# Performance work log

Hardware: AMD Instinct MI355X
Metric: run time of the kernel (lower is better)

Reference implementation:

```python
"""Two-layer hybrid streaming-encoder trunk (interleaved token mixers, macaron SwiGLU channel mixer).

Layer i uses token mixer (i mod 2): 0 -> S5-style diagonal complex state-space layer (MIMO per channel group,
ZOH discretisation, associative scan over positions); 1 -> stick-breaking attention (no softmax, no positional
encoding, strictly causal, QK-norm). Each layer: x += 1/2 FFN1(norm x); x += mixer(norm x); x += 1/2 FFN2(norm x).

Inputs: x (BATCH, SEQ, D_MODEL) float32 plus per-layer parameters (stacked along a leading layer axis).
Output: (BATCH, SEQ, D_MODEL).
"""
import math
import jax, jax.numpy as jnp
from jax import lax

D_MODEL = 2048
BATCH = 4
SEQ = 4096
DEPTH = 2

CHUNK = 64
N_MIXERS = 2
N_A = (DEPTH + 1) // 2
N_B = DEPTH // 2
S5_GROUP = 16
S5_GROUPS = D_MODEL // S5_GROUP
S5_STATE = 64
S5_DT_MIN = 0.001
S5_DT_MAX = 0.1
SB_HEAD_DIM = 128
SB_HEADS = D_MODEL // SB_HEAD_DIM
Q_BLOCK = 128
D_FF = 5632
FFN_RES = 0.5
EPS = 1e-6


def rmsnorm(x, g):
    xf = x.astype(jnp.float32)
    y = xf * lax.rsqrt(jnp.mean(xf * xf, axis=-1, keepdims=True) + EPS)
    return (y * g.astype(jnp.float32)).astype(x.dtype)


def swiglu(h, w_gate, w_up, w_down):
    return (jax.nn.silu(h @ w_gate) * (h @ w_up)) @ w_down


def _complex_scan_combine(left, right):
    a1r, a1i, b1r, b1i = left
    a2r, a2i, b2r, b2i = right
    return (a2r * a1r - a2i * a1i,
            a2r * a1i + a2i * a1r,
            a2r * b1r - a2i * b1i + b2r,
            a2r * b1i + a2i * b1r + b2i)


def s5_mixer(h, w_in, lam_re, lam_im, log_dt, b_re, b_im, c_re, c_im, d_skip, w_glu, b_glu, w_out):
    """h: (B, L, D). Groups of 16 channels each drive a 64-dim complex diagonal state."""
    f32 = jnp.float32
    bsz, seq, _ = h.shape
    n_chunks = seq // CHUNK
    u = (h @ w_in).astype(f32)
    dt = jnp.exp(log_dt.astype(f32))[:, None]
    lr = jnp.minimum(lam_re.astype(f32), -1e-4)
    li = lam_im.astype(f32)
    mag = jnp.exp(lr * dt)
    ab_re = mag * jnp.cos(li * dt)
    ab_im = mag * jnp.sin(li * dt)
    den = lr * lr + li * li
    n_re = ab_re - 1.0
    f_re = (n_re * lr + ab_im * li) / den
    f_im = (ab_im * lr - n_re * li) / den
    br = b_re.astype(f32)
    bi = b_im.astype(f32)
    bb_re = f_re[..., None] * br - f_im[..., None] * bi
    bb_im = f_re[..., None] * bi + f_im[..., None] * br
    cr = c_re.astype(f32)
    ci = c_im.astype(f32)

    uc = u.reshape(bsz, n_chunks, CHUNK, S5_GROUPS, S5_GROUP).transpose(1, 0, 2, 3, 4)
    a_re = jnp.broadcast_to(ab_re, (bsz, CHUNK, S5_GROUPS, S5_STATE))
    a_im = jnp.broadcast_to(ab_im, (bsz, CHUNK, S5_GROUPS, S5_STATE))

    def chunk_step(carry, u_chunk):
        s_re0, s_im0 = carry
        bu_re = jnp.einsum('bcgh,gph->bcgp', u_chunk, bb_re)
        bu_im = jnp.einsum('bcgh,gph->bcgp', u_chunk, bb_im)
        bu_re = bu_re.at[:, 0].add(ab_re * s_re0 - ab_im * s_im0)
        bu_im = bu_im.at[:, 0].add(ab_re * s_im0 + ab_im * s_re0)
        _, _, s_re, s_im = lax.associative_scan(_complex_scan_combine, (a_re, a_im, bu_re, bu_im), axis=1)
        y = jnp.einsum('bcgp,ghp->bcgh', s_re, cr) - jnp.einsum('bcgp,ghp->bcgh', s_im, ci)
        return (s_re[:, -1], s_im[:, -1]), y

    s0 = jnp.zeros((bsz, S5_GROUPS, S5_STATE), f32)
    _, yc = lax.scan(chunk_step, (s0, s0), uc)
    y = yc.transpose(1, 0, 2, 3, 4).reshape(bsz, seq, S5_GROUPS * S5_GROUP)
    y = y + d_skip.astype(f32) * u
    y = jax.nn.gelu(y).astype(h.dtype)
    y = y * jax.nn.sigmoid(y @ w_glu + b_glu)
    return y @ w_out


def stick_breaking_mixer(h, w_qkv, g_q, g_k, w_o):
    """Strictly causal stick-breaking attention swept in 128-query blocks."""
    f32 = jnp.float32
    bsz, seq, _ = h.shape
    qkv = (h @ w_qkv).reshape(bsz, seq, 3, SB_HEADS, SB_HEAD_DIM)
    q = rmsnorm(qkv[:, :, 0], g_q).transpose(0, 2, 1, 3)
    k = rmsnorm(qkv[:, :, 1], g_k).transpose(0, 2, 1, 3)
    v = qkv[:, :, 2].transpose(0, 2, 1, 3)
    scale = 1.0 / math.sqrt(SB_HEAD_DIM)
    outs = []
    for blk in range(seq // Q_BLOCK):
        q0 = blk * Q_BLOCK
        kv_len = q0 + Q_BLOCK
        qb = q[:, :, q0:kv_len].astype(f32)
        kb = k[:, :, :kv_len].astype(f32)
        vb = v[:, :, :kv_len]
        z = jnp.einsum('bhqd,bhkd->bhqk', qb, kb) * scale
        t_idx = q0 + jnp.arange(Q_BLOCK)[:, None]
        s_idx = jnp.arange(kv_len)[None, :]
        past = s_idx < t_idx
        log_beta = jax.nn.log_sigmoid(z)
        log_keep = jnp.where(past, jax.nn.log_sigmoid(-z), 0.0)
        log_stick = lax.cumsum(log_keep, axis=3, reverse=True) - log_keep
        w = jnp.where(past, jnp.exp(log_beta + log_stick), 0.0)
        outs.append(jnp.einsum('bhqk,bhkd->bhqd', w.astype(v.dtype), vb))
    o = jnp.concatenate(outs, axis=2)
    o = o.transpose(0, 2, 1, 3).reshape(bsz, seq, SB_HEADS * SB_HEAD_DIM)
    return o @ w_o


def setup_inputs(seed: int = 0) -> dict:
    key = jax.random.key(seed)
    ks = iter(jax.random.split(key, 40))
    f32 = jnp.float32
    D, F = D_MODEL, D_FF
    G, H, P = S5_GROUPS, S5_GROUP, S5_STATE

    def nrm(shape, scale):
        return jax.random.normal(next(ks), shape, f32) * scale

    def gain(shape):
        return jnp.ones(shape, f32) + 0.02 * jax.random.normal(next(ks), shape, f32)

    x = jax.random.normal(next(ks), (BATCH, SEQ, D), f32)
    norm_ffn1 = gain((DEPTH, D))
    ffn1_w_gate = nrm((DEPTH, D, F), D ** -0.5)
    ffn1_w_up = nrm((DEPTH, D, F), D ** -0.5)
    ffn1_w_down = nrm((DEPTH, F, D), F ** -0.5)
    norm_mix = gain((DEPTH, D))
    s5_w_in = nrm((N_A, D, G * H), D ** -0.5)
    s5_lam_re = -0.5 + 0.01 * jax.random.normal(next(ks), (N_A, G, P), f32)
    s5_lam_im = math.pi * jnp.arange(P, dtype=f32)[None, None, :] + 0.01 * jax.random.normal(next(ks), (N_A, G, P), f32)
    s5_log_dt = jax.random.uniform(next(ks), (N_A, G), f32, math.log(S5_DT_MIN), math.log(S5_DT_MAX))
    s5_b_re = nrm((N_A, G, P, H), (2 * H) ** -0.5)
    s5_b_im = nrm((N_A, G, P, H), (2 * H) ** -0.5)
    s5_c_re = nrm((N_A, G, H, P), P ** -0.5)
    s5_c_im = nrm((N_A, G, H, P), P ** -0.5)
    s5_d = nrm((N_A, G * H), 1.0)
    s5_w_glu = nrm((N_A, G * H, G * H), (G * H) ** -0.5)
    s5_b_glu = nrm((N_A, G * H), 0.01)
    s5_w_out = nrm((N_A, G * H, D), (G * H) ** -0.5)
    sb_w_qkv = nrm((N_B, D, 3 * SB_HEADS * SB_HEAD_DIM), D ** -0.5)
    sb_g_q = gain((N_B, SB_HEAD_DIM))
    sb_g_k = gain((N_B, SB_HEAD_DIM))
    sb_w_o = nrm((N_B, SB_HEADS * SB_HEAD_DIM, D), (SB_HEADS * SB_HEAD_DIM) ** -0.5)
    norm_ffn2 = gain((DEPTH, D))
    ffn2_w_gate = nrm((DEPTH, D, F), D ** -0.5)
    ffn2_w_up = nrm((DEPTH, D, F), D ** -0.5)
    ffn2_w_down = nrm((DEPTH, F, D), F ** -0.5)
    return {
        "x": x,
        "norm_ffn1": norm_ffn1, "ffn1_w_gate": ffn1_w_gate, "ffn1_w_up": ffn1_w_up, "ffn1_w_down": ffn1_w_down,
        "norm_mix": norm_mix,
        "s5_w_in": s5_w_in, "s5_lam_re": s5_lam_re, "s5_lam_im": s5_lam_im, "s5_log_dt": s5_log_dt,
        "s5_b_re": s5_b_re, "s5_b_im": s5_b_im, "s5_c_re": s5_c_re, "s5_c_im": s5_c_im, "s5_d": s5_d,
        "s5_w_glu": s5_w_glu, "s5_b_glu": s5_b_glu, "s5_w_out": s5_w_out,
        "sb_w_qkv": sb_w_qkv, "sb_g_q": sb_g_q, "sb_g_k": sb_g_k, "sb_w_o": sb_w_o,
        "norm_ffn2": norm_ffn2, "ffn2_w_gate": ffn2_w_gate, "ffn2_w_up": ffn2_w_up, "ffn2_w_down": ffn2_w_down,
    }


def reference(x, norm_ffn1, ffn1_w_gate, ffn1_w_up, ffn1_w_down, norm_mix,
              s5_w_in, s5_lam_re, s5_lam_im, s5_log_dt, s5_b_re, s5_b_im, s5_c_re, s5_c_im, s5_d,
              s5_w_glu, s5_b_glu, s5_w_out,
              sb_w_qkv, sb_g_q, sb_g_k, sb_w_o,
              norm_ffn2, ffn2_w_gate, ffn2_w_up, ffn2_w_down):
    for i in range(DEPTH):
        h = rmsnorm(x, norm_ffn1[i])
        x = x + FFN_RES * swiglu(h, ffn1_w_gate[i], ffn1_w_up[i], ffn1_w_down[i])
        h = rmsnorm(x, norm_mix[i])
        j = i // N_MIXERS
        if i % N_MIXERS == 0:
            x = x + s5_mixer(h, s5_w_in[j], s5_lam_re[j], s5_lam_im[j], s5_log_dt[j],
                             s5_b_re[j], s5_b_im[j], s5_c_re[j], s5_c_im[j], s5_d[j],
                             s5_w_glu[j], s5_b_glu[j], s5_w_out[j])
        else:
            x = x + stick_breaking_mixer(h, sb_w_qkv[j], sb_g_q[j], sb_g_k[j], sb_w_o[j])
        h = rmsnorm(x, norm_ffn2[i])
        x = x + FFN_RES * swiglu(h, ffn2_w_gate[i], ffn2_w_up[i], ffn2_w_down[i])
    return x
```

## Files before the change

kernel.hip:

```cpp
#include <hip/hip_runtime.h>
#include <hip/hip_cooperative_groups.h>
#include <cstdio>
#include <cstdint>
namespace cg = cooperative_groups;
#ifndef MK_MULTI
#define MK_MULTI 0
#endif
namespace pg8 {
#define PG8_LAS __attribute__((address_space(3)))
typedef unsigned short bf16_t;
typedef short bf16x8 __attribute__((ext_vector_type(8)));
typedef float f32x4 __attribute__((ext_vector_type(4)));
typedef unsigned u32x4 __attribute__((ext_vector_type(4)));
constexpr int BM = 256, BK = 64, HALF = 128, HTB = HALF * BK * 2  , STAGE_BYTES = 8 * HTB, NXCD = 8, WGM = 8;

__host__ __device__ __forceinline__ int lds_byte(int r, int c) { const int st = (r >> 4) * 2 + (c >> 5), rr = r & 15, cc = c & 31, ob = rr * 64 + cc * 2; return st * 1024 + (ob ^ (((ob >> 9) & 1) << 5)); }
__host__ __device__ __forceinline__ void stage_rc(int b, int& R, int& C) { const int st = b / 1024, sb = b % 1024, swz = sb ^ (((sb >> 9) & 1) << 5); R = (st >> 1) * 16 + swz / 64; C = (st & 1) * 32 + (swz % 64) / 2; }
__host__ __device__ __forceinline__ int perm32(int rho) { const int n = rho >> 4, i = rho & 15; return 8 * (i >> 2) + 4 * n + (i & 3); }

struct Unit { int pm, pn; };
struct Gemm { const bf16_t* A; const bf16_t* Bt; int M, N, K; };

struct StaticOrder {
    int nM, nN, nwg, G, c, wgm;
// ... 503 lines not shown
    LAS unsigned char* sbuf = lds + wave * 16384 + 4096;
    const float* U = (const float*)(P.ws + WS_BIG); const f32x2* E = (const f32x2*)(P.ws + WS_E); bf16* Y = (bf16*)(P.ws + WS_T1);
    const int fr = lane & 15, fq = lane >> 4;
    for (int task = gw; task < BATCH * S5G * NQ; task += NGW) {
        const int g = task % S5G, b = (task / S5G) % BATCH, q = task / (S5G * BATCH);
        float are, aim; f32x2 bb[16]; s5_setup(P, g, lane, are, aim, bb);
        float aqr = are, aqi = aim;
#pragma unroll
        for (int i = 0; i < 10; ++i) { const float nr = aqr * aqr - aqi * aqi, ni = 2.0f * aqr * aqi; aqr = nr; aqi = ni; }
        float sre = 0.f, sim = 0.f;
        for (int q2 = 0; q2 < q; ++q2) { const f32x2 e = E[((size_t)(b * NQ + q2) * S5G + g) * S5P + lane];
            const float nr = fmaf(aqr, sre, fmaf(-aqi, sim, e.x)), ni = fmaf(aqr, sim, fmaf(aqi, sre, e.y)); sre = nr; sim = ni; }
        bf16x8 ac[4];
#pragma unroll
        for (int ks = 0; ks < 4; ++ks) { const f32x4 cr = *(const f32x4*)(P.in[I_CRE] + (size_t)(g * S5H + fr) * S5P + 16 * ks + 4 * fq), ci = *(const f32x4*)(P.in[I_CIM] + (size_t)(g * S5H + fr) * S5P + 16 * ks + 4 * fq);
            v4u w; w.x = pk_bf16(cr.x, -ci.x); w.y = pk_bf16(cr.y, -ci.y); w.z = pk_bf16(cr.z, -ci.z); w.w = pk_bf16(cr.w, -ci.w); ac[ks] = __builtin_bit_cast(bf16x8, w); }
        const f32x4 dsk = *(const f32x4*)(P.in[I_DSK] + g * S5H + 4 * fq);
        f32x4 pre[4]; s5_load_u(U, b * SEQ + q * QLEN, g, lane, pre);
#pragma unroll 1
        for (int c = 0; c < CPQ; ++c) {
            const int row0 = b * SEQ + q * QLEN + c * CHUNK;
            s5_put_u(ubuf, lane, pre);
            s5_load_u(U, b * SEQ + q * QLEN + (c + 1 < CPQ ? c + 1 : c) * CHUNK, g, lane, pre);
#pragma unroll 1
            for (int half = 0; half < 2; ++half) {
#pragma unroll 2
                for (int tt = 0; tt < 32; tt += 4) s5_step4<true>(ubuf + (half * 32 + tt) * 16, bb, are, aim, sre, sim, sbuf + tt * 272 + 4 * lane);
                LDS_WAIT();
#pragma unroll
                for (int tile = 0; tile < 2; ++tile) { f32x4 acc = {0.f, 0.f, 0.f, 0.f};
#pragma unroll
                    for (int ks = 0; ks < 4; ++ks) { const bf16x8 sb = *(const LAS bf16x8*)(sbuf + (tile * 16 + fr) * 272 + 64 * ks + 16 * fq);
                        acc = __builtin_amdgcn_mfma_f32_16x16x32_bf16(ac[ks], sb, acc, 0, 0, 0); }
                    const int t = half * 32 + tile * 16 + fr;
                    const f32x4 uu = *(const LAS f32x4*)(ubuf + t * 16 + 4 * fq);
                    v2u w; w.x = pk_bf16(gelu_tanh(acc[0] + dsk[0] * uu[0]), gelu_tanh(acc[1] + dsk[1] * uu[1])); w.y = pk_bf16(gelu_tanh(acc[2] + dsk[2] * uu[2]), gelu_tanh(acc[3] + dsk[3] * uu[3]));
                    *(v2u*)(Y + (size_t)(row0 + t) * D + g * S5H + 4 * fq) = w; }
                LDS_WAIT();
            }
        }
    }
}


constexpr int S5W = 17920, S5_UB = 0, S5_BU = 2048, S5_PLANE = 64 * 80, S5_SB = S5_BU + 2 * S5_PLANE;
static_assert(S5_SB + 16 * 272 <= S5W, "S5 LDS map");
__device__ __forceinline__ void s5_disc(const Params& P, int g, int p, float& are, float& aim, float& fre, float& fim) {
    const float dt = expf(P.in[I_LDT][g]);
    const float lr = fminf(P.in[I_LRE][g * S5P + p], -1e-4f), li = P.in[I_LIM][g * S5P + p];
    const float mag = expf(lr * dt); float sn, cs; sincos_acc(li * dt, sn, cs);
    are = mag * cs; aim = mag * sn;
    const float den = lr * lr + li * li, nre = are - 1.0f;
    fre = (nre * lr + aim * li) / den; fim = (aim * lr - nre * li) / den;
}
__device__ __forceinline__ void s5_bops(const Params& P, int g, int fr, int fq, bf16x8 (&bop)[8]) {
    const int hq = fq & 1; const bool live = fq < 2;
#pragma unroll
    for (int pb = 0; pb < 4; ++pb) { const int p = 16 * pb + fr;
        float are, aim, fre, fim; s5_disc(P, g, p, are, aim, fre, fim);
        const f32x4* br = (const f32x4*)(P.in[I_BRE] + (size_t)(g * S5P + p) * S5H + 8 * hq); const f32x4* bi = (const f32x4*)(P.in[I_BIM] + (size_t)(g * S5P + p) * S5H + 8 * hq);
        const f32x4 r0 = br[0], r1 = br[1], i0 = bi[0], i1 = bi[1];
        float re[8], im[8];
#pragma unroll
        for (int e = 0; e < 4; ++e) { re[e] = fre * r0[e] - fim * i0[e]; im[e] = fre * i0[e] + fim * r0[e]; re[4 + e] = fre * r1[e] - fim * i1[e]; im[4 + e] = fre * i1[e] + fim * r1[e]; }
        v4u wr, wi; wr.x = pk_bf16(re[0], re[1]); wr.y = pk_bf16(re[2], re[3]); wr.z = pk_bf16(re[4], re[5]); wr.w = pk_bf16(re[6], re[7]);
        wi.x = pk_bf16(im[0], im[1]); wi.y = pk_bf16(im[2], im[3]); wi.z = pk_bf16(im[4], im[5]); wi.w = pk_bf16(im[6], im[7]);
        if (!live) { wr = (v4u){0u, 0u, 0u, 0u}; wi = wr; }
        bop[2 * pb] = __builtin_bit_cast(bf16x8, wr); bop[2 * pb + 1] = __builtin_bit_cast(bf16x8, wi); }
}
__device__ __forceinline__ void s5_load_ub(const bf16* U, int row0, int g, int lane, v4u (&pre)[2]) {
    const v4u* src = (const v4u*)(U + (size_t)(row0 + lane) * D + g * S5H); pre[0] = src[0]; pre[1] = src[1];
}
__device__ __forceinline__ void s5_put_ub(LAS unsigned char* ub, int lane, const v4u (&pre)[2]) {
    *(LAS v4u*)(ub + lane * 32) = pre[0]; *(LAS v4u*)(ub + lane * 32 + 16) = pre[1];
    LDS_WAIT();
}
__device__ __forceinline__ void s5_put_u_bf16(LAS unsigned char* ub, int lane, const f32x4 (&pre)[4]) {
    v4u a, b; a.x = pk_bf16(pre[0].x, pre[0].y); a.y = pk_bf16(pre[0].z, pre[0].w); a.z = pk_bf16(pre[1].x, pre[1].y); a.w = pk_bf16(pre[1].z, pre[1].w);
    b.x = pk_bf16(pre[2].x, pre[2].y); b.y = pk_bf16(pre[2].z, pre[2].w); b.z = pk_bf16(pre[3].x, pre[3].y); b.w = pk_bf16(pre[3].z, pre[3].w);
    *(LAS v4u*)(ub + lane * 32) = a; *(LAS v4u*)(ub + lane * 32 + 16) = b;
    LDS_WAIT();
}
__device__ __forceinline__ void s5_bu16(LAS unsigned char* wl, int t0, int fr, int fq, const bf16x8 (&bop)[8]) {
    v4u araw = *(const LAS v4u*)(wl + S5_UB + (t0 + fr) * 32 + 16 * (fq & 1)); if (fq >= 2) araw = (v4u){0u, 0u, 0u, 0u};
    const bf16x8 af = __builtin_bit_cast(bf16x8, araw);
    f32x4 acc[8];
#pragma unroll
    for (int nt = 0; nt < 8; ++nt) { acc[nt] = (f32x4){0.f, 0.f, 0.f, 0.f};
        acc[nt] = __builtin_amdgcn_mfma_f32_16x16x32_bf16(af, bop[nt], acc[nt], 0, 0, 0); }
    asm volatile("s_nop 15\n\ts_nop 15" : "+v"(acc[0]), "+v"(acc[1]), "+v"(acc[2]), "+v"(acc[3]), "+v"(acc[4]), "+v"(acc[5]), "+v"(acc[6]), "+v"(acc[7]) :: "memory");
#pragma unroll
    for (int nt = 0; nt < 8; ++nt) *(LAS f32x4*)(wl + S5_BU + (nt & 1) * S5_PLANE + (16 * (nt >> 1) + fr) * 80 + 16 * fq) = acc[nt];
    asm volatile("" :: "v"(af));
    LDS_WAIT();
}
template <bool STORE>
__device__ __forceinline__ void s5_scan16(LAS unsigned char* wl, int lane, float are, float aim, float& sre, float& sim) {
    f32x4 re4[4], im4[4];
#pragma unroll
    for (int q = 0; q < 4; ++q) { re4[q] = *(const LAS f32x4*)(wl + S5_BU + lane * 80 + 16 * q); im4[q] = *(const LAS f32x4*)(wl + S5_BU + S5_PLANE + lane * 80 + 16 * q); }
#pragma unroll
    for (int q = 0; q < 4; ++q)
#pragma unroll
        for (int e = 0; e < 4; ++e) { const float nre = fmaf(are, sre, fmaf(-aim, sim, re4[q][e])), nim = fmaf(are, sim, fmaf(aim, sre, im4[q][e])); sre = nre; sim = nim;
            if (STORE) *(LAS unsigned*)(wl + S5_SB + (4 * q + e) * 272 + 4 * lane) = pk_bf16(sre, sim); }
    LDS_WAIT();
}
__device__ __forceinline__ void s5_pass_a2(const Params& P, LAS unsigned char* lds, int gw, int NGW, int wave, int lane) {
    LAS unsigned char* wl = lds + wave * S5W;
    const bf16* U = (const bf16*)(P.ws + WS_BIG); f32x2* E = (f32x2*)(P.ws + WS_E);
    const int fr = lane & 15, fq = lane >> 4;
    for (int task = gw; task < BATCH * S5G * (NQ - 1); task += NGW) {
        const int g = task % S5G, b = (task / S5G) % BATCH, q = task / (S5G * BATCH);
        float are, aim, fre, fim; s5_disc(P, g, lane, are, aim, fre, fim);
        bf16x8 bop[8]; s5_bops(P, g, fr, fq, bop);
        float sre = 0.f, sim = 0.f;
        v4u pre[2]; s5_load_ub(U, b * SEQ + q * QLEN, g, lane, pre);
#pragma unroll 1
        for (int c = 0; c < CPQ; ++c) {
            s5_put_ub(wl + S5_UB, lane, pre);
            s5_load_ub(U, b * SEQ + q * QLEN + (c + 1 < CPQ ? c + 1 : c) * CHUNK, g, lane, pre);
#pragma unroll 1
            for (int blk = 0; blk < 4; ++blk) { s5_bu16(wl, 16 * blk, fr, fq, bop); s5_scan16<false>(wl, lane, are, aim, sre, sim); }
        }
        E[((size_t)(b * NQ + q) * S5G + g) * S5P + lane] = (f32x2){sre, sim};
    }
}
__device__ __forceinline__ void s5_pass_b2(const Params& P, LAS unsigned char* lds, int gw, int NGW, int wave, int lane) {
    LAS unsigned char* wl = lds + wave * S5W;
    const bf16* U = (const bf16*)(P.ws + WS_BIG); const f32x2* E = (const f32x2*)(P.ws + WS_E); bf16* Y = (bf16*)(P.ws + WS_T1);
    const int fr = lane & 15, fq = lane >> 4;
    for (int task = gw; task < BATCH * S5G * NQ; task += NGW) {
        const int g = task % S5G, b = (task / S5G) % BATCH, q = task / (S5G * BATCH);
        float are, aim, fre, fim; s5_disc(P, g, lane, are, aim, fre, fim);
        bf16x8 bop[8]; s5_bops(P, g, fr, fq, bop);
        float aqr = are, aqi = aim;
#pragma unroll
        for (int i = 0; i < 10; ++i) { const float nr = aqr * aqr - aqi * aqi, ni = 2.0f * aqr * aqi; aqr = nr; aqi = ni; }
        float sre = 0.f, sim = 0.f;
        for (int q2 = 0; q2 < q; ++q2) { const f32x2 e = E[((size_t)(b * NQ + q2) * S5G + g) * S5P + lane];
            const float nr = fmaf(aqr, sre, fmaf(-aqi, sim, e.x)), ni = fmaf(aqr, sim, fmaf(aqi, sre, e.y)); sre = nr; sim = ni; }
        bf16x8 ac[4];
#pragma unroll
        for (int ks = 0; ks < 4; ++ks) { const f32x4 cr = *(const f32x4*)(P.in[I_CRE] + (size_t)(g * S5H + fr) * S5P + 16 * ks + 4 * fq), ci = *(const f32x4*)(P.in[I_CIM] + (size_t)(g * S5H + fr) * S5P + 16 * ks + 4 * fq);
            v4u w; w.x = pk_bf16(cr.x, -ci.x); w.y = pk_bf16(cr.y, -ci.y); w.z = pk_bf16(cr.z, -ci.z); w.w = pk_bf16(cr.w, -ci.w); ac[ks] = __builtin_bit_cast(bf16x8, w); }
        const f32x4 dsk = *(const f32x4*)(P.in[I_DSK] + g * S5H + 4 * fq);
        v4u pre[2]; s5_load_ub(U, b * SEQ + q * QLEN, g, lane, pre);
#pragma unroll 1
        for (int c = 0; c < CPQ; ++c) {
            const int row0 = b * SEQ + q * QLEN + c * CHUNK;
            s5_put_ub(wl + S5_UB, lane, pre);
            s5_load_ub(U, b * SEQ + q * QLEN + (c + 1 < CPQ ? c + 1 : c) * CHUNK, g, lane, pre);
#pragma unroll 1
            for (int blk = 0; blk < 4; ++blk) {
                s5_bu16(wl, 16 * blk, fr, fq, bop);
                s5_scan16<true>(wl, lane, are, aim, sre, sim);
                f32x4 acc = {0.f, 0.f, 0.f, 0.f};
#pragma unroll
                for (int ks = 0; ks < 4; ++ks) { const bf16x8 sb = *(const LAS bf16x8*)(wl + S5_SB + fr * 272 + 64 * ks + 16 * fq);
                    acc = __builtin_amdgcn_mfma_f32_16x16x32_bf16(ac[ks], sb, acc, 0, 0, 0); }
                asm volatile("s_nop 15" : "+v"(acc) :: "memory");
                const int t = 16 * blk + fr;
                const v2u ur = *(const LAS v2u*)(wl + S5_UB + t * 32 + 8 * fq);
                const float u0 = bf_lo(ur.x), u1 = bf_hi(ur.x), u2 = bf_lo(ur.y), u3 = bf_hi(ur.y);
                v2u w; w.x = pk_bf16(gelu_tanh(acc[0] + dsk[0] * u0), gelu_tanh(acc[1] + dsk[1] * u1)); w.y = pk_bf16(gelu_tanh(acc[2] + dsk[2] * u2), gelu_tanh(acc[3] + dsk[3] * u3));
                *(v2u*)(Y + (size_t)(row0 + t) * D + g * S5H + 4 * fq) = w;
                LDS_WAIT();
            }
        }
    }
}

__device__ __forceinline__ void sb_prep(const Params& P, LAS unsigned char* lds, int gw, int NGW, int wave, int lane) {
    bf16* QKV = (bf16*)(P.ws + WS_BIG); bf16* Vt = (bf16*)(P.ws + WS_T1);
    for (int task = gw; task < 2 * M; task += NGW) {
        const int m = task >> 1, which = task & 1;
        bf16* ptr = QKV + (size_t)m * NQKV + which * D + (lane >> 2) * HD + (lane & 3) * 32;
        const float* gain = P.in[which ? I_GK : I_GQ] + (lane & 3) * 32;
        v4u raw[4]; float v[32]; float ss = 0.f;
#pragma unroll
        for (int q = 0; q < 4; ++q) raw[q] = ((const v4u*)ptr)[q];
#pragma unroll
        for (int q = 0; q < 4; ++q)
#pragma unroll
            for (int e = 0; e < 4; ++e) { const unsigned w = raw[q][e]; v[8 * q + 2 * e] = bf_lo(w); v[8 * q + 2 * e + 1] = bf_hi(w); }
#pragma unroll
        for (int i = 0; i < 32; ++i) ss += v[i] * v[i];
        ss += __shfl_xor(ss, 1); ss += __shfl_xor(ss, 2);
        float rstd = 1.0f / sqrtf(ss * (1.f / HD) + EPS); if (!which) rstd *= 0.08838834764831845f;
#pragma unroll
        for (int q = 0; q < 4; ++q) { const f32x4 g0 = *(const f32x4*)(gain + 8 * q), g1 = *(const f32x4*)(gain + 8 * q + 4);
            v4u w; w.x = pk_bf16(v[8 * q] * rstd * g0.x, v[8 * q + 1] * rstd * g0.y); w.y = pk_bf16(v[8 * q + 2] * rstd * g0.z, v[8 * q + 3] * rstd * g0.w);
            w.z = pk_bf16(v[8 * q + 4] * rstd * g1.x, v[8 * q + 5] * rstd * g1.y); w.w = pk_bf16(v[8 * q + 6] * rstd * g1.z, v[8 * q + 7] * rstd * g1.w);
            ((v4u*)ptr)[q] = w; }
    }
    LAS unsigned char* tile = lds + wave * 16384;
    for (int task = gw; task < BATCH * NH * (SEQ / 32); task += NGW) {
        const int tb = task % (SEQ / 32), hh = (task / (SEQ / 32)) % NH, b = task / ((SEQ / 32) * NH);
#pragma unroll
        for (int i = 0; i < 8; ++i) { const int id = i * 64 + lane, tok = id >> 4, c = id & 15;
            const v4u x = *(const v4u*)(QKV + (size_t)(b * SEQ + tb * 32 + tok) * NQKV + 2 * D + hh * HD + c * 8);
            *(LAS v4u*)(tile + tok * 272 + c * 16) = x; }
        LDS_WAIT();
#pragma unroll
        for (int i = 0; i < 8; ++i) { const int id = i * 64 + lane, d = id >> 2, c = id & 3;
            unsigned short e[8];
#pragma unroll
            for (int j = 0; j < 8; ++j) e[j] = *(const LAS unsigned short*)(tile + (c * 8 + j) * 272 + d * 2);
            v4u w; w.x = e[0] | ((unsigned)e[1] << 16); w.y = e[2] | ((unsigned)e[3] << 16); w.z = e[4] | ((unsigned)e[5] << 16); w.w = e[6] | ((unsigned)e[7] << 16);
            *(v4u*)(Vt + ((size_t)((b * NH + hh) * HD + d)) * SEQ + tb * 32 + c * 8) = w; }
        LDS_WAIT();
    }
}
#define MFMA32(a, b, c) __builtin_amdgcn_mfma_f32_32x32x16_bf16((a), (b), (c), 0, 0, 0)
constexpr int AT_KSTR = 272, AT_VSTR = 72, AT_KBYTES = 32 * AT_KSTR, AT_WAVE_BYTES = AT_KBYTES + 128 * AT_VSTR;
__device__ __forceinline__ void sb_attn(const Params& P, LAS unsigned char* lds, int gw, int NGW, int wave, int lane) {
    const bf16* QKV = (const bf16*)(P.ws + WS_BIG); const bf16* Vt = (const bf16*)(P.ws + WS_T1); bf16* O = (bf16*)(P.ws + WS_T2);
    const int r = lane & 31, h = lane >> 5;
    LAS unsigned char* kbuf = lds + wave * AT_WAVE_BYTES; LAS unsigned char* vbuf = kbuf + AT_KBYTES;
    const int krow_l = lane >> 4, kc = lane & 15, vrow_l = lane >> 2, vc = lane & 3;
    for (int task = gw; task < BATCH * NH * (SEQ / 32); task += NGW) {
        const int qb = task % (SEQ / 32), hh = (task / (SEQ / 32)) % NH, b = task / ((SEQ / 32) * NH);
        const int q0 = 32 * qb, tq = q0 + r;
        const bf16* qrow = QKV + (size_t)(b * SEQ + q0 + r) * NQKV + hh * HD + 8 * h;
        bf16x8 qf[8];
#pragma unroll
        for (int s = 0; s < 8; ++s) qf[s] = *(const bf16x8*)(qrow + 16 * s);
        f32x16 o[4];
#pragma unroll
        for (int dt = 0; dt < 4; ++dt)
#pragma unroll
            for (int i = 0; i < 16; ++i) o[dt][i] = 0.f;
        float R = 0.f;
        const char* kbase = (const char*)(QKV + (size_t)(b * SEQ) * NQKV + D + hh * HD);
        const char* vbase = (const char*)(Vt + ((size_t)((b * NH + hh) * HD)) * SEQ);
        unsigned koff = (unsigned)(krow_l * NQKV + 8 * kc) * 2u, voff = (unsigned)(vrow_l * SEQ + 8 * vc) * 2u;
        asm volatile("" : "+v"(koff), "+v"(voff));
        v4u kraw[8], vraw[8];
#pragma unroll
        for (int i = 0; i < 8; ++i) { kraw[i] = *(const v4u*)(kbase + (size_t)(32 * qb + 4 * i) * (NQKV * 2) + koff); vraw[i] = *(const v4u*)(vbase + (size_t)(16 * i * SEQ + 32 * qb) * 2 + voff); }
        for (int kt = qb; kt >= 0; --kt) {
            const int k0 = 32 * kt;
#pragma unroll
            for (int i = 0; i < 8; ++i) { *(LAS v4u*)(kbuf + (4 * i + krow_l) * AT_KSTR + 16 * kc) = kraw[i];
                LAS v2u* vd = (LAS v2u*)(vbuf + (16 * i + vrow_l) * AT_VSTR + 16 * vc); vd[0] = (v2u){vraw[i].x, vraw[i].y}; vd[1] = (v2u){vraw[i].z, vraw[i].w}; }
            LDS_WAIT();
            { const int kn = kt > 0 ? kt - 1 : 0;
#pragma unroll
              for (int i = 0; i < 8; ++i) { kraw[i] = *(const v4u*)(kbase + (size_t)(32 * kn + 4 * i) * (NQKV * 2) + koff); vraw[i] = *(const v4u*)(vbase + (size_t)(16 * i * SEQ + 32 * kn) * 2 + voff); } }
            f32x16 x;
#pragma unroll
            for (int i = 0; i < 16; ++i) x[i] = 0.f;
#pragma unroll
            for (int s = 0; s < 8; ++s) { const bf16x8 kf = *(const LAS bf16x8*)(kbuf + r * AT_KSTR + 32 * s + 16 * h); x = MFMA32(kf, qf[s], x); }
            asm volatile("s_nop 7" ::: "memory");
            float lk[16], lb[16];
#pragma unroll
            for (int i = 0; i < 16; ++i) { const float z = x[i];
                const float sp = fmaxf(z, 0.f) + __builtin_amdgcn_logf(1.0f + __builtin_amdgcn_exp2f(-fabsf(z)));
                const int key = k0 + (i & 3) + 8 * (i >> 2) + 4 * h;
                lk[i] = (key < tq) ? -sp : 0.f; lb[i] = z - sp; }
            float gs[4], gp[4], e0[4], e1[4], e2[4];
#pragma unroll
            for (int g = 0; g < 4; ++g) { e2[g] = lk[4 * g + 3]; e1[g] = e2[g] + lk[4 * g + 2]; e0[g] = e1[g] + lk[4 * g + 1]; gs[g] = e0[g] + lk[4 * g]; gp[g] = __shfl_xor(gs[g], 32); }
            const float T0 = gs[0] + gp[0], T1 = gs[1] + gp[1], T2 = gs[2] + gp[2], T3 = gs[3] + gp[3];
            float base[4]; base[3] = R; base[2] = R + T3; base[1] = base[2] + T2; base[0] = base[1] + T1;
            const float total = (base[0] - R) + T0;
            float w[16];
#pragma unroll
            for (int g = 0; g < 4; ++g) { const float bg = base[g] + (h == 0 ? gp[g] : 0.f);
                const float s0 = bg + e0[g], s1 = bg + e1[g], s2 = bg + e2[g], s3 = bg;
                const int key = k0 + 8 * g + 4 * h;
                w[4 * g + 0] = (key + 0 < tq) ? __builtin_amdgcn_exp2f(lb[4 * g + 0] + s0) : 0.f;
                w[4 * g + 1] = (key + 1 < tq) ? __builtin_amdgcn_exp2f(lb[4 * g + 1] + s1) : 0.f;
                w[4 * g + 2] = (key + 2 < tq) ? __builtin_amdgcn_exp2f(lb[4 * g + 2] + s2) : 0.f;
                w[4 * g + 3] = (key + 3 < tq) ? __builtin_amdgcn_exp2f(lb[4 * g + 3] + s3) : 0.f; }
            R += total;
#pragma unroll
            for (int s = 0; s < 2; ++s) { v4u pw; pw.x = pk_bf16(w[8 * s], w[8 * s + 1]); pw.y = pk_bf16(w[8 * s + 2], w[8 * s + 3]); pw.z = pk_bf16(w[8 * s + 4], w[8 * s + 5]); pw.w = pk_bf16(w[8 * s + 6], w[8 * s + 7]);
                const bf16x8 xs = __builtin_bit_cast(bf16x8, pw);
#pragma unroll
                for (int dt = 0; dt < 4; ++dt) { const LAS unsigned char* vp = vbuf + (32 * dt + r) * AT_VSTR + 32 * s + 8 * h; const v2u lo = *(const LAS v2u*)vp, hi = *(const LAS v2u*)(vp + 16);
                    v4u pv; pv.x = lo.x; pv.y = lo.y; pv.z = hi.x; pv.w = hi.y;
                    o[dt] = MFMA32(__builtin_bit_cast(bf16x8, pv), xs, o[dt]); } }
            LDS_WAIT();
            if (__ballot(R > -152.0f) == 0ull) break;
        }
        asm volatile("s_nop 15" ::: "memory");
        bf16* orow = O + (size_t)(b * SEQ + q0 + r) * D + hh * HD + 4 * h;
#pragma unroll
        for (int dt = 0; dt < 4; ++dt)
#pragma unroll
            for (int g = 0; g < 4; ++g) { v2u w2; w2.x = pk_bf16(o[dt][4 * g], o[dt][4 * g + 1]); w2.y = pk_bf16(o[dt][4 * g + 2], o[dt][4 * g + 3]); *(v2u*)(orow + 32 * dt + 8 * g) = w2; }
    }
}

#define XB_TMO      128
#define XB_XCNT(j)  (256  + 64 * (j))
#define XB_XSUB(j)  (1280 + 64 * (j))
#define XB_XGEN(j)  (2304 + 64 * (j))
#define XB_TOP      3328
#define XB_TOPGEN   3392
#define XCD_BAR_WORDS 3456
#define XB_SPIN_CAP (1u << 18)

__device__ __forceinline__ unsigned xb_ld(unsigned* p)              { return __hip_atomic_load(p, __ATOMIC_RELAXED, __HIP_MEMORY_SCOPE_AGENT); }
__device__ __forceinline__ unsigned xb_add(unsigned* p, unsigned v) { return __hip_atomic_fetch_add(p, v, __ATOMIC_RELAXED, __HIP_MEMORY_SCOPE_AGENT); }
__device__ __forceinline__ unsigned xb_xcc_id() { return (unsigned)__builtin_amdgcn_s_getreg((3 << 11) | 20) & 0xFu; }
#define XB_SPIN(cond, bar) do { unsigned _sp = 0; while (cond) { __builtin_amdgcn_s_sleep(1); \
    if ((++_sp & 255u) == 0u) { if (xb_ld(&(bar)[XB_TMO])) break; if (_sp > XB_SPIN_CAP) { atomicAdd(&(bar)[XB_TMO], 1u); break; } } } } while (0)

struct XcdBarrier {
    unsigned* bar; unsigned x;
    volatile LAS unsigned* st;
};

__device__ __forceinline__ XcdBarrier xcd_barrier_post(unsigned* bar, volatile LAS unsigned* st) {
    XcdBarrier b; b.bar = bar; b.x = xb_xcc_id(); b.st = st;
    if (threadIdx.x == 0) (void)xb_add(&bar[XB_XCNT(b.x)], 1u);
    return b;
}
__device__ __forceinline__ void xcd_barrier_complete(unsigned* bar, unsigned x, unsigned& nloc, unsigned& nx) {
    const unsigned G = gridDim.x * gridDim.y * gridDim.z;
    unsigned sum, cnt, mine, sp = 0u;
    for (;;) {
        sum = 0u; cnt = 0u; mine = 0u;
#pragma unroll
        for (unsigned j = 0; j < 16; ++j) { const unsigned c = xb_ld(&bar[XB_XCNT(j)]); sum += c; cnt += (c > 0u) ? 1u : 0u; mine = (j == x) ? c : mine; }
        if (sum == G) break;
        __builtin_amdgcn_s_sleep(1);
        if ((++sp & 255u) == 0u) { if (xb_ld(&bar[XB_TMO])) break; if (sp > XB_SPIN_CAP) { atomicAdd(&bar[XB_TMO], 1u); break; } }
    }
    nloc = mine > 0u ? mine : 1u; nx = cnt > 0u ? cnt : 1u;
}

__device__ __forceinline__ void xcd_barrier(const XcdBarrier& b) {
    asm volatile("s_waitcnt vmcnt(0)" ::: "memory");
    __syncthreads();
    if (threadIdx.x == 0) {
        unsigned* bar = b.bar;
        __builtin_amdgcn_s_waitcnt(0);
        unsigned nloc = b.st[0], nx = b.st[1];
        if (nloc == 0u) { xcd_barrier_complete(bar, b.x, nloc, nx); b.st[0] = nloc; b.st[1] = nx; }
        const unsigned old = xb_add(&bar[XB_XSUB(b.x)], 1u);
        const unsigned gen = old / nloc;
        if (old + 1u == (gen + 1u) * nloc) {
            __builtin_amdgcn_fence(__ATOMIC_RELEASE, "agent");
            asm volatile("s_waitcnt vmcnt(0)" ::: "memory");
            const unsigned og = xb_add(&bar[XB_TOP], 1u);
            const unsigned tg = og / nx;
            if (og + 1u == (tg + 1u) * nx) xb_add(&bar[XB_TOPGEN], 1u);
            else XB_SPIN(xb_ld(&bar[XB_TOPGEN]) == tg, bar);
            __builtin_amdgcn_fence(__ATOMIC_ACQUIRE, "agent");
            xb_add(&bar[XB_XGEN(b.x)], 1u);
            asm volatile("s_waitcnt vmcnt(0)" ::: "memory");
        } else {
            XB_SPIN(xb_ld(&bar[XB_XGEN(b.x)]) == gen, bar);
            __builtin_amdgcn_fence(__ATOMIC_ACQUIRE, "agent");
            asm volatile("s_waitcnt vmcnt(0)" ::: "memory");
        }
    }
    __syncthreads();
}

constexpr int NPH = 17;
enum { T_P0 = 0, T_UP, T_DOWN, T_NORM, T_WIN, T_S5A, T_S5B, T_GLU, T_WOUT, T_QKV, T_PREP, T_ATTN, T_WO };
__global__ void __launch_bounds__(NTHREADS, 2) fwd_megakernel(Params P) {
    extern __shared__ __attribute__((aligned(16))) unsigned char lds_raw[];
    LAS unsigned char* lds = (LAS unsigned char*)lds_raw;
    cg::grid_group grid = cg::this_grid();
    volatile LAS unsigned* bst = (volatile LAS unsigned*)(lds + LDS_MISC);
    if (threadIdx.x < 4) bst[threadIdx.x] = 0u;
    __syncthreads();
    XcdBarrier xbar; xbar.bar = (unsigned*)(P.ws + WS_BAR); xbar.x = 0; xbar.st = bst;
    if (!MK_MULTI) xbar = xcd_barrier_post((unsigned*)(P.ws + WS_BAR), bst);
    for (int ph = P.ph_lo; ph < P.ph_hi; ++ph) {
        int tid = threadIdx.x; asm volatile("" : "+v"(tid));
        const int lane = tid & 63, wave = __builtin_amdgcn_readfirstlane(tid >> 6);
        const int G = gridDim.x, gw = blockIdx.x * NWAVES + wave, NGW = G * NWAVES;
        unsigned char* ws = P.ws;
        bf16* Hb = (bf16*)(ws + WS_H);
        int type, idx = 0;
        int ssi = 0, sso = 6;
        switch (ph) {
            case 0: type = T_P0; break;
            case 1: type = T_UP; idx = 0; ssi = 0; break;   case 2: type = T_DOWN; idx = 0; sso = 1; break;
            case 3: type = T_WIN; ssi = 1; break; case 4: type = T_S5A; break; case 5: type = T_S5B; break; case 6: type = T_GLU; break; case 7: type = T_WOUT; sso = 2; break;
            case 8: type = T_UP; idx = 1; ssi = 2; break;   case 9: type = T_DOWN; idx = 1; sso = 3; break;
            case 10: type = T_UP; idx = 2; ssi = 3; break;  case 11: type = T_DOWN; idx = 2; sso = 4; break;
            case 12: type = T_QKV; ssi = 4; break; case 13: type = T_ATTN; break; case 14: type = T_WO; sso = 5; break;
            case 15: type = T_UP; idx = 3; ssi = 5; break;  default: type = T_DOWN; idx = 3; break;
        }
        const float* SSi = (const float*)(ws + WS_SS) + (size_t)ssi * M; float* SSo = (float*)(ws + WS_SS) + (size_t)sso * M;
        if (type == T_P0) p0_phase(P, lds, gw, NGW, wave, lane);
        else if (type == T_UP) {
            pg8::Gemm g{Hb, (const bf16*)(ws + WS_WGU + (size_t)idx * FFN_SET_BYTES), M, 2 * FF, D}; pg8::StaticOrder S; S.init(M, 2 * FF, G, (int)blockIdx.x);
            pg8::EpiSwiGLU E{(bf16*)(ws + WS_BIG), FF, SSi, lds};
            pg8::gemm_phase<pg8::EpiSwiGLU, pg8::StaticOrder, true, true>(lds, g, S, E, tid);
        } else if (type == T_DOWN || type == T_WOUT || type == T_WO) {
            const bf16* A = type == T_DOWN ? (const bf16*)(ws + WS_BIG) : (const bf16*)(ws + WS_T2);
            const bf16* Bt = type == T_DOWN ? (const bf16*)(ws + WS_WGU + (size_t)idx * FFN_SET_BYTES + WGU_BYTES) : type == T_WOUT ? (const bf16*)(ws + WS_WOUT) : (const bf16*)(ws + WS_WO);
            const int K = type == T_DOWN ? FF : D;
            pg8::Gemm g{A, Bt, M, D, K}; pg8::StaticOrder S; S.init(M, D, G, (int)blockIdx.x, 4);
            pg8::EpiRes E{ph == NPH - 1 ? P.out : nullptr, D, type == T_DOWN ? 1 : 0, Hb, SSo};
            pg8::gemm_phase<pg8::EpiRes, pg8::StaticOrder, true, true>(lds, g, S, E, tid);
        } else if (type == T_WIN) {
            pg8::Gemm g{Hb, (const bf16*)(ws + WS_WIN), M, D, D}; pg8::StaticOrder S; S.init(M, D, G, (int)blockIdx.x);
            pg8::EpiBf16 E{(bf16*)(ws + WS_BIG), D, SSi, lds};
            pg8::gemm_phase<pg8::EpiBf16, pg8::StaticOrder, true, true>(lds, g, S, E, tid);
        } else if (type == T_S5A) s5_pass_a2(P, lds, gw, NGW, wave, lane);
        else if (type == T_S5B) s5_pass_b2(P, lds, gw, NGW, wave, lane);
        else if (type == T_GLU) {
            pg8::Gemm g{(const bf16*)(ws + WS_T1), (const bf16*)(ws + WS_WGLU), M, D, D}; pg8::StaticOrder S; S.init(M, D, G, (int)blockIdx.x);
            pg8::EpiGlu E{(const bf16*)(ws + WS_T1), (bf16*)(ws + WS_T2), D, P.in[I_BGLU]};
            pg8::gemm_phase<pg8::EpiGlu, pg8::StaticOrder, true, true>(lds, g, S, E, tid);
        } else if (type == T_QKV) {
            pg8::Gemm g{Hb, (const bf16*)(ws + WS_WQKV), M, NQKV, D}; pg8::StaticOrder S; S.init(M, NQKV, G, (int)blockIdx.x);
            pg8::EpiQKV E{(bf16*)(ws + WS_BIG), NQKV, SSi, lds, P.in[I_GQ], P.in[I_GK], (bf16*)(ws + WS_T1)};
            pg8::gemm_phase<pg8::EpiQKV, pg8::StaticOrder, true, true>(lds, g, S, E, tid);
        } else if (type == T_PREP) sb_prep(P, lds, gw, NGW, wave, lane);
        else if (type == T_ATTN) sb_attn(P, lds, gw, NGW, wave, lane);
        if (ph + 1 < P.ph_hi) { if (ph == 0) grid.sync(); else xcd_barrier(xbar); }
    }
}

extern "C" void kernel_launch(void* const* d_in, const int* in_sizes, int n_in, void* d_out, int out_size, void* d_ws, size_t ws_size, hipStream_t stream) {
    static int grid = 0;
    if (grid == 0) {
        if (n_in != 26 || in_sizes[0] != M * D || out_size != M * D || ws_size < WS_END) { fprintf(stderr, "kernel_launch: unexpected shapes (n_in %d, in0 %d, out %d, ws %zu)\n", n_in, n_in > 0 ? in_sizes[0] : -1, out_size, ws_size); grid = -1; return; }
        int dev = 0, cus = 0, per_cu = 0;
        if (hipGetDevice(&dev) != hipSuccess || hipDeviceGetAttribute(&cus, hipDeviceAttributeMultiprocessorCount, dev) != hipSuccess) { fprintf(stderr, "kernel_launch: device query failed\n"); grid = -1; return; }
        if (hipFuncSetAttribute((const void*)fwd_megakernel, hipFuncAttributeMaxDynamicSharedMemorySize, LDS_BYTES) != hipSuccess) { fprintf(stderr, "kernel_launch: hipFuncSetAttribute failed\n"); grid = -1; return; }
        if (hipOccupancyMaxActiveBlocksPerMultiprocessor(&per_cu, (const void*)fwd_megakernel, NTHREADS, LDS_BYTES) != hipSuccess || per_cu < 1) { fprintf(stderr, "kernel_launch: occupancy query says %d blocks per CU\n", per_cu); per_cu = 1; }
        (void)hipGetLastError();
        grid = cus * per_cu;
        fprintf(stderr, "kernel_launch: grid %d (%d CUs x %d)\n", grid, cus, per_cu);
    }
    if (grid < 0) return;
    Params p{};
    for (int i = 0; i < 26; ++i) p.in[i] = (const float*)d_in[i];
    p.out = (float*)d_out; p.ws = (unsigned char*)d_ws;
#if MK_MULTI
    for (int ph = 0; ph < NPH; ++ph) { p.ph_lo = ph; p.ph_hi = ph + 1;
        hipLaunchKernelGGL(fwd_megakernel, dim3(grid), dim3(NTHREADS), LDS_BYTES, stream, p);
        const hipError_t le = hipPeekAtLastError(); if (le != hipSuccess) { fprintf(stderr, "kernel_launch: launch %d failed: %s\n", ph, hipGetErrorName(le)); break; } }
#else
    p.ph_lo = 0; p.ph_hi = NPH;
    if (hipMemsetAsync((char*)d_ws + WS_BAR, 0, XCD_BAR_WORDS * 4, stream) != hipSuccess) { fprintf(stderr, "kernel_launch: memset failed\n"); return; }
    void* args[] = {&p};
    const hipError_t le = hipLaunchCooperativeKernel((const void*)fwd_megakernel, dim3(grid), dim3(NTHREADS), args, LDS_BYTES, stream);
    if (le != hipSuccess) fprintf(stderr, "kernel_launch: cooperative launch failed: %s (grid %d)\n", hipGetErrorString(le), grid);
#endif
}
```

Before: 5.237 ms.

## Use XCD-local barriers at GEMM phase seams when block-to-XCD mapping is verified

```diff
diff --git a/kernel.hip b/kernel.hip
--- a/kernel.hip
+++ b/kernel.hip
@@ -829,6 +829,10 @@
 #define XB_TOP      3328
 #define XB_TOPGEN   3392
 #define XCD_BAR_WORDS 3456
+#define XL_SUB(j)   (3456 + 64 * (j))
+#define XL_GEN(j)   (4480 + 64 * (j))
+#define XL_MAP(x)   (5504 + 64 * (x))
+#define XL_BAR_WORDS 6016
 #define XB_SPIN_CAP (1u << 18)
 
 __device__ __forceinline__ unsigned xb_ld(unsigned* p)              { return __hip_atomic_load(p, __ATOMIC_RELAXED, __HIP_MEMORY_SCOPE_AGENT); }
@@ -890,6 +894,24 @@
     __syncthreads();
 }
 
+__device__ __forceinline__ void xcd_local_barrier(const XcdBarrier& b) {
+    asm volatile("s_waitcnt vmcnt(0)" ::: "memory");
+    __syncthreads();
+    if (threadIdx.x == 0) {
+        unsigned* bar = b.bar;
+        __builtin_amdgcn_s_waitcnt(0);
+        unsigned nloc = b.st[0], nx = b.st[1];
+        if (nloc == 0u) { xcd_barrier_complete(bar, b.x, nloc, nx); b.st[0] = nloc; b.st[1] = nx; }
+        const unsigned old = xb_add(&bar[XL_SUB(b.x)], 1u);
+        const unsigned gen = old / nloc;
+        if (old + 1u == (gen + 1u) * nloc) xb_add(&bar[XL_GEN(b.x)], 1u);
+        else XB_SPIN(xb_ld(&bar[XL_GEN(b.x)]) == gen, bar);
+        __builtin_amdgcn_fence(__ATOMIC_ACQUIRE, "agent");
+        asm volatile("s_waitcnt vmcnt(0)" ::: "memory");
+    }
+    __syncthreads();
+}
+
 constexpr int NPH = 17;
 enum { T_P0 = 0, T_UP, T_DOWN, T_NORM, T_WIN, T_S5A, T_S5B, T_GLU, T_WOUT, T_QKV, T_PREP, T_ATTN, T_WO };
 __global__ void __launch_bounds__(NTHREADS, 2) fwd_megakernel(Params P) {
@@ -900,7 +922,8 @@
     if (threadIdx.x < 4) bst[threadIdx.x] = 0u;
     __syncthreads();
     XcdBarrier xbar; xbar.bar = (unsigned*)(P.ws + WS_BAR); xbar.x = 0; xbar.st = bst;
-    if (!MK_MULTI) xbar = xcd_barrier_post((unsigned*)(P.ws + WS_BAR), bst);
+    if (!MK_MULTI) { xbar = xcd_barrier_post((unsigned*)(P.ws + WS_BAR), bst);
+        if (threadIdx.x == 0) __hip_atomic_fetch_or((unsigned*)(P.ws + WS_BAR) + XL_MAP(blockIdx.x & 7), 1u << xbar.x, __ATOMIC_RELAXED, __HIP_MEMORY_SCOPE_AGENT); }
     for (int ph = P.ph_lo; ph < P.ph_hi; ++ph) {
         int tid = threadIdx.x; asm volatile("" : "+v"(tid));
         const int lane = tid & 63, wave = __builtin_amdgcn_readfirstlane(tid >> 6);
@@ -947,7 +970,14 @@
             pg8::gemm_phase<pg8::EpiQKV, pg8::StaticOrder, true, true>(lds, g, S, E, tid);
         } else if (type == T_PREP) sb_prep(P, lds, gw, NGW, wave, lane);
         else if (type == T_ATTN) sb_attn(P, lds, gw, NGW, wave, lane);
-        if (ph + 1 < P.ph_hi) { if (ph == 0) grid.sync(); else xcd_barrier(xbar); }
+        if (ph + 1 < P.ph_hi) {
+            if (ph == 0) { grid.sync();
+                if (threadIdx.x == 0) { unsigned ok = (gridDim.x % 8u == 0u) ? 1u : 0u;
+                    for (int xx = 0; xx < 8; ++xx) { const unsigned mk = xb_ld((unsigned*)(P.ws + WS_BAR) + XL_MAP(xx)); ok &= (mk != 0u && (mk & (mk - 1u)) == 0u) ? 1u : 0u; }
+                    bst[2] = ok; }
+                __syncthreads(); }
+            else { const bool gemm_seam = (ph == 1 || (ph >= 6 && ph <= 10) || ph == 14 || ph == 15);
+                if (gemm_seam && bst[2] != 0u) xcd_local_barrier(xbar); else xcd_barrier(xbar); } }
     }
 }
 
@@ -973,7 +1003,7 @@
         const hipError_t le = hipPeekAtLastError(); if (le != hipSuccess) { fprintf(stderr, "kernel_launch: launch %d failed: %s\n", ph, hipGetErrorName(le)); break; } }
 #else
     p.ph_lo = 0; p.ph_hi = NPH;
-    if (hipMemsetAsync((char*)d_ws + WS_BAR, 0, XCD_BAR_WORDS * 4, stream) != hipSuccess) { fprintf(stderr, "kernel_launch: memset failed\n"); return; }
+    if (hipMemsetAsync((char*)d_ws + WS_BAR, 0, XL_BAR_WORDS * 4, stream) != hipSuccess) { fprintf(stderr, "kernel_launch: memset failed\n"); return; }
     void* args[] = {&p};
     const hipError_t le = hipLaunchCooperativeKernel((const void*)fwd_megakernel, dim3(grid), dim3(NTHREADS), args, LDS_BYTES, stream);
     if (le != hipSuccess) fprintf(stderr, "kernel_launch: cooperative launch failed: %s (grid %d)\n", hipGetErrorString(le), grid);
```

Result: no change. 5.215 ms (-0.4%).
